# Kernel optimization log

Hardware: AMD Instinct MI355X
Metric: run time of the kernel (lower is better)

Reference implementation:

```python
import jax, jax.numpy as jnp
from jax import lax

D_MODEL = 1024
BATCH = 4
SEQ = 4096
DEPTH = 2

MEM_LEN = 256
D_MIX = D_MODEL
HEAD_DIM = 64
SG_WIDTH = D_MIX // 2
SG_GROUPS = SG_WIDTH // HEAD_DIM
SG_CHUNK = 128
NSA_WIDTH = D_MIX - SG_WIDTH
NSA_HEADS = NSA_WIDTH // HEAD_DIM
NSA_KV_HEADS = 2
NSA_GROUP = NSA_HEADS // NSA_KV_HEADS
KV_WIDTH = NSA_KV_HEADS * HEAD_DIM
N_BRANCH = 3
CMP_BLOCK = 32
CMP_STRIDE = 16
CMP_HIDDEN = 256
SLC_BLOCK = 64
SLC_TOPK = 16
WINDOW = 512
Q_BLOCK = 128
FORCE_SCORE = 1e4
IN_COLS = 2 * SG_WIDTH + NSA_WIDTH + 6 * KV_WIDTH + NSA_HEADS * N_BRANCH
MEM_HEADS = 4
MEM_HEAD_DIM = 128
D_FF = 4 * D_MODEL
EPS = 1e-6


def rms_norm(x, g):
    xf = x.astype(jnp.float32)
    y = xf * lax.rsqrt(jnp.mean(xf * xf, axis=-1, keepdims=True) + EPS)
    return (y * g.astype(jnp.float32)).astype(x.dtype)


def layer_norm(x, g, b):
    xf = x.astype(jnp.float32)
    mu = jnp.mean(xf, axis=-1, keepdims=True)
    xc = xf - mu
    y = xc * lax.rsqrt(jnp.mean(xc * xc, axis=-1, keepdims=True) + EPS)
    return (y * g.astype(jnp.float32) + b.astype(jnp.float32)).astype(x.dtype)


def masked_softmax(s, mask):
    s = jnp.where(mask, s.astype(jnp.float32), -jnp.inf)
    m = jnp.max(s, axis=-1, keepdims=True)
    m = jnp.where(jnp.isfinite(m), m, 0.0)
    e = jnp.exp(s - m)
    d = jnp.sum(e, axis=-1, keepdims=True)
    return e / jnp.where(d > 0, d, 1.0)


def spatial_gating_unit(u, v, ln_g, ln_b, w_s, b_s):
    B, T, _ = u.shape
    v = layer_norm(v, ln_g, ln_b)
    vb = v.reshape(B, T // SG_CHUNK, SG_CHUNK, SG_GROUPS, HEAD_DIM)
    causal = jnp.tril(jnp.ones((SG_CHUNK, SG_CHUNK), dtype=bool))
    w = jnp.where(causal[None], w_s, 0)
    s = jnp.einsum('gts,bcsgd->bctgd', w, vb) + b_s.T[None, None, :, :, None]
    return u * s.reshape(B, T, SG_WIDTH)


def compress_blocks(k, pos, w1, b1, w2, b2):
    B, T, H, d = k.shape
    kc = k.reshape(B, T // CMP_STRIDE, CMP_STRIDE, H, d)
    blocks = jnp.concatenate([kc[:, :-1], kc[:, 1:]], axis=2) + pos[None, None, :, None, :]
    flat = blocks.transpose(0, 1, 3, 2, 4).reshape(B, -1, H, CMP_BLOCK * d)
    h = jax.nn.gelu(flat @ w1 + b1)
    return h @ w2 + b2


def nsa_attention(q, kv, gate_logits, q_norm_g, k_norm_g, cmp_pos, cmp_w1, cmp_b1, cmp_w2, cmp_b2):
    B, T = q.shape[:2]
    H, G, d = NSA_KV_HEADS, NSA_GROUP, HEAD_DIM
    n_cmp = T // CMP_STRIDE - 1
    n_slc = T // SLC_BLOCK
    n_sel = min(SLC_TOPK, n_slc)
    n_qb = T // Q_BLOCK
    scale = HEAD_DIM ** -0.5
    t_pos = jnp.arange(T)

    q = rms_norm(q.reshape(B, T, H, G, d), q_norm_g)
    k_cmp, v_cmp, k_slc, v_slc, k_win, v_win = [
        a.reshape(B, T, H, d) for a in jnp.split(kv, 6, axis=-1)]

    kc = rms_norm(compress_blocks(k_cmp, cmp_pos[0], cmp_w1[0], cmp_b1[0], cmp_w2[0], cmp_b2[0]), k_norm_g[0])
    vc = compress_blocks(v_cmp, cmp_pos[1], cmp_w1[1], cmp_b1[1], cmp_w2[1], cmp_b2[1])
    s_cmp = jnp.einsum('bthgd,bnhd->bhgtn', q, kc) * scale
    cmp_end = jnp.arange(n_cmp) * CMP_STRIDE + CMP_BLOCK - 1
    p_cmp = masked_softmax(s_cmp, cmp_end[None, :] <= t_pos[:, None])
    o_cmp = jnp.einsum('bhgtn,bnhd->bthgd', p_cmp.astype(vc.dtype), vc)

    cs = jnp.arange(n_cmp) * CMP_STRIDE
    ss = jnp.arange(n_slc) * SLC_BLOCK
    overlap = jnp.clip(jnp.minimum(cs[:, None] + CMP_BLOCK, ss[None, :] + SLC_BLOCK)
                       - jnp.maximum(cs[:, None], ss[None, :]), 0, None).astype(jnp.float32) / CMP_BLOCK
    imp = jnp.einsum('bhgtn,nj->bhtj', p_cmp, overlap)
    t_blk = t_pos[:, None] // SLC_BLOCK
    j = jnp.arange(n_slc)[None, :]
    forced = (j == 0) | (j == t_blk) | (j == t_blk - 1)
    imp = jnp.where(forced, FORCE_SCORE, jnp.where(j <= t_blk, imp, -FORCE_SCORE))
    _, sel = lax.top_k(imp, n_sel)

    k_slc = rms_norm(k_slc, k_norm_g[1])
    kb = k_slc.reshape(B, n_slc, SLC_BLOCK, H, d).transpose(0, 3, 1, 2, 4)
    vb = v_slc.reshape(B, n_slc, SLC_BLOCK, H, d).transpose(0, 3, 1, 2, 4)
    qb = q.reshape(B, n_qb, Q_BLOCK, H, G, d).transpose(1, 0, 2, 3, 4, 5)
    sb = sel.reshape(B, H, n_qb, Q_BLOCK, n_sel).transpose(2, 0, 1, 3, 4)
    tb = t_pos.reshape(n_qb, Q_BLOCK)
    bi = jnp.arange(B)[:, None, None, None]
    hi = jnp.arange(H)[None, :, None, None]

    def selected_block(args):
        qc, ic, tc = args
        kg = kb[bi, hi, ic].reshape(B, H, Q_BLOCK, n_sel * SLC_BLOCK, d)
        vg = vb[bi, hi, ic].reshape(B, H, Q_BLOCK, n_sel * SLC_BLOCK, d)
        key_pos = (ic[..., None] * SLC_BLOCK + jnp.arange(SLC_BLOCK)).reshape(B, H, Q_BLOCK, n_sel * SLC_BLOCK)
        mask = (key_pos <= tc[None, None, :, None])[:, :, None]
        s = jnp.einsum('bthgd,bhtmd->bhgtm', qc, kg) * scale
        p = masked_softmax(s, mask)
        return jnp.einsum('bhgtm,bhtmd->bthgd', p.astype(vg.dtype), vg)

    o_slc = lax.map(selected_block, (qb, sb, tb)).transpose(1, 0, 2, 3, 4, 5).reshape(B, T, H, G, d)

    k_win = rms_norm(k_win, k_norm_g[2])
    pad = ((0, 0), (WINDOW, 0), (0, 0), (0, 0))
    kp = jnp.pad(k_win, pad)
    vp = jnp.pad(v_win, pad)
    win_idx = jnp.arange(n_qb)[:, None] * Q_BLOCK + jnp.arange(WINDOW + Q_BLOCK)[None, :]
    kw = kp[:, win_idx]
    vw = vp[:, win_idx]
    qw = q.reshape(B, n_qb, Q_BLOCK, H, G, d)
    s_win = jnp.einsum('bcthgd,bckhd->bhgctk', qw, kw) * scale
    q_abs = tb[:, :, None]
    k_abs = (win_idx - WINDOW)[:, None, :]
    win_mask = (k_abs <= q_abs) & (k_abs > q_abs - WINDOW) & (k_abs >= 0)
    p_win = masked_softmax(s_win, win_mask)
    o_win = jnp.einsum('bhgctk,bckhd->bcthgd', p_win.astype(vw.dtype), vw).reshape(B, T, H, G, d)

    g = jax.nn.sigmoid(gate_logits.astype(jnp.float32)).reshape(B, T, H, G, N_BRANCH).astype(q.dtype)
    o = g[..., 0:1] * o_cmp + g[..., 1:2] * o_slc + g[..., 2:3] * o_win
    return o.reshape(B, T, NSA_WIDTH)


def memory_cross_attention(h, mem, kv_norm_g, w_mq, w_mkv, q_g, k_g, w_mo):
    B, T, _ = h.shape
    M = mem.shape[1]
    q = rms_norm((h @ w_mq).reshape(B, T, MEM_HEADS, MEM_HEAD_DIM), q_g)
    k, v = jnp.split(rms_norm(mem, kv_norm_g) @ w_mkv, 2, axis=-1)
    k = rms_norm(k.reshape(B, M, MEM_HEADS, MEM_HEAD_DIM), k_g)
    v = v.reshape(B, M, MEM_HEADS, MEM_HEAD_DIM)
    s = jnp.einsum('bthd,bmhd->bhtm', q, k) * MEM_HEAD_DIM ** -0.5
    p = jax.nn.softmax(s.astype(jnp.float32), axis=-1).astype(v.dtype)
    o = jnp.einsum('bhtm,bmhd->bthd', p, v).reshape(B, T, MEM_HEADS * MEM_HEAD_DIM)
    return o @ w_mo


def setup_inputs(seed: int = 0) -> dict:
    key = jax.random.key(seed)
    ks = jax.random.split(key, 32)

    def nrm(k, shape, scale):
        return jax.random.normal(k, shape, jnp.float32) * scale

    def gain(k, shape):
        return 1.0 + 0.05 * jax.random.normal(k, shape, jnp.float32)

    L = DEPTH
    return {
        'x': nrm(ks[0], (BATCH, SEQ, D_MODEL), 1.0),
        'mem': nrm(ks[1], (BATCH, MEM_LEN, D_MODEL), 1.0),
        'norm_mix_g': gain(ks[2], (L, D_MODEL)),
        'w_in': nrm(ks[3], (L, D_MODEL, IN_COLS), D_MODEL ** -0.5),
        'sg_ln_g': gain(ks[4], (L, SG_WIDTH)),
        'sg_ln_b': nrm(ks[5], (L, SG_WIDTH), 0.02),
        'sg_w': nrm(ks[6], (L, SG_GROUPS, SG_CHUNK, SG_CHUNK), SG_CHUNK ** -0.5),
        'sg_b': 1.0 + nrm(ks[7], (L, SG_GROUPS, SG_CHUNK), 0.1),
        'q_norm_g': gain(ks[8], (L, HEAD_DIM)),
        'k_norm_g': gain(ks[9], (L, N_BRANCH, HEAD_DIM)),
        'cmp_pos': nrm(ks[10], (L, 2, CMP_BLOCK, HEAD_DIM), 0.5),
        'cmp_w1': nrm(ks[11], (L, 2, CMP_BLOCK * HEAD_DIM, CMP_HIDDEN), (CMP_BLOCK * HEAD_DIM) ** -0.5),
        'cmp_b1': nrm(ks[12], (L, 2, CMP_HIDDEN), 0.02),
        'cmp_w2': nrm(ks[13], (L, 2, CMP_HIDDEN, HEAD_DIM), CMP_HIDDEN ** -0.5),
        'cmp_b2': nrm(ks[14], (L, 2, HEAD_DIM), 0.02),
        'mix_out_g': gain(ks[15], (L, 2, SG_WIDTH)),
        'w_out': nrm(ks[16], (L, D_MIX, D_MODEL), D_MIX ** -0.5),
        'norm_mem_g': gain(ks[17], (L, D_MODEL)),
        'mem_kv_norm_g': gain(ks[18], (L, D_MODEL)),
        'w_mq': nrm(ks[19], (L, D_MODEL, MEM_HEADS * MEM_HEAD_DIM), D_MODEL ** -0.5),
        'w_mkv': nrm(ks[20], (L, D_MODEL, 2 * MEM_HEADS * MEM_HEAD_DIM), D_MODEL ** -0.5),
        'mem_q_norm_g': gain(ks[21], (L, MEM_HEAD_DIM)),
        'mem_k_norm_g': gain(ks[22], (L, MEM_HEAD_DIM)),
        'w_mo': nrm(ks[23], (L, MEM_HEADS * MEM_HEAD_DIM, D_MODEL), (MEM_HEADS * MEM_HEAD_DIM) ** -0.5),
        'norm_ffn_g': gain(ks[24], (L, D_MODEL)),
        'w_ff1': nrm(ks[25], (L, D_MODEL, D_FF), D_MODEL ** -0.5),
        'w_ff2': nrm(ks[26], (L, D_FF, D_MODEL), D_FF ** -0.5),
    }


def reference(x, mem, norm_mix_g, w_in, sg_ln_g, sg_ln_b, sg_w, sg_b, q_norm_g, k_norm_g,
              cmp_pos, cmp_w1, cmp_b1, cmp_w2, cmp_b2, mix_out_g, w_out,
              norm_mem_g, mem_kv_norm_g, w_mq, w_mkv, mem_q_norm_g, mem_k_norm_g, w_mo,
              norm_ffn_g, w_ff1, w_ff2):
    splits = [SG_WIDTH, 2 * SG_WIDTH, 2 * SG_WIDTH + NSA_WIDTH,
              2 * SG_WIDTH + NSA_WIDTH + 6 * KV_WIDTH]
    for l in range(DEPTH):
        h = rms_norm(x, norm_mix_g[l])
        z = h @ w_in[l]
        u, v, q, kv, gl = jnp.split(z, splits, axis=-1)
        a = spatial_gating_unit(jax.nn.gelu(u), jax.nn.gelu(v), sg_ln_g[l], sg_ln_b[l], sg_w[l], sg_b[l])
        b = nsa_attention(q, kv, gl, q_norm_g[l], k_norm_g[l], cmp_pos[l], cmp_w1[l], cmp_b1[l],
                          cmp_w2[l], cmp_b2[l])
        mixed = jnp.concatenate([rms_norm(a, mix_out_g[l, 0]), rms_norm(b, mix_out_g[l, 1])], axis=-1)
        x = x + mixed @ w_out[l]
        x = x + memory_cross_attention(rms_norm(x, norm_mem_g[l]), mem, mem_kv_norm_g[l], w_mq[l],
                                       w_mkv[l], mem_q_norm_g[l], mem_k_norm_g[l], w_mo[l])
        h = rms_norm(x, norm_ffn_g[l])
        x = x + jnp.square(jax.nn.relu(h @ w_ff1[l])) @ w_ff2[l]
    return x
```

## Files before the change

kernel.hip:

```cpp
#include <hip/hip_runtime.h>
#include <hip/hip_cooperative_groups.h>
#include <stdint.h>
#include <math.h>

namespace pg8 {
#define PG8_LAS __attribute__((address_space(3)))
typedef unsigned short bf16_t;
typedef short bf16x8 __attribute__((ext_vector_type(8)));
typedef float f32x4 __attribute__((ext_vector_type(4)));
typedef float f32x2 __attribute__((ext_vector_type(2)));
typedef unsigned u32x4 __attribute__((ext_vector_type(4)));
typedef unsigned u32x2 __attribute__((ext_vector_type(2)));
constexpr int BM = 256, BK = 64, HALF = 128, HTB = HALF * BK * 2, STAGE_BYTES = 8 * HTB, NXCD = 8, WGM = 8;

__host__ __device__ __forceinline__ int lds_byte(int r, int c) { const int st = (r >> 4) * 2 + (c >> 5), rr = r & 15, cc = c & 31, ob = rr * 64 + cc * 2; return st * 1024 + (ob ^ (((ob >> 9) & 1) << 5)); }
__host__ __device__ __forceinline__ void stage_rc(int b, int& R, int& C) { const int st = b / 1024, sb = b % 1024, swz = sb ^ (((sb >> 9) & 1) << 5); R = (st >> 1) * 16 + swz / 64; C = (st & 1) * 32 + (swz % 64) / 2; }
__host__ __device__ __forceinline__ int perm32(int rho) { const int n = rho >> 4, i = rho & 15; return 8 * (i >> 2) + 4 * n + (i & 3); }

struct Unit { int pm, pn; };
struct Gemm { const bf16_t* A; const bf16_t* Bt; int K; int lda; int kstepA; size_t a_s0, a_s1; };
__device__ __forceinline__ Gemm make_gemm(const bf16_t* A, const bf16_t* Bt, int K) { Gemm g; g.A = A; g.Bt = Bt; g.K = K; g.lda = K; g.kstepA = BK * 2; g.a_s0 = (size_t)BM * K * 2; g.a_s1 = 2 * g.a_s0; return g; }

struct StaticOrder {
    int nM, nN, nwg, G, c;
// ... 172 lines not shown
#undef PG8_SB
#undef PG8_STAGE
#undef PG8_LDA
#undef PG8_LDB
#undef PG8_MMA
#undef PG8_WAIT_V
#undef PG8_WAIT_L
#undef PG8_BAR
#undef PG8_SCHED
}
}

#ifndef MK_PROBE_N
#define MK_PROBE_N 0
#endif
#ifndef MK_PROBE_PRO
#define MK_PROBE_PRO 0
#endif
#ifndef MK_PROBE_KIND
#define MK_PROBE_KIND 3
#endif
#ifndef MK_PROBE_PARTS
#define MK_PROBE_PARTS 15
#endif

namespace mk {
using pg8::bf16_t; using pg8::f32x4; using pg8::u32x4; using pg8::u32x2; using pg8::cvt_pk_bf16;
#define LAS __attribute__((address_space(3)))
constexpr int NB = 4, T = 4096, D = 1024, NTOK = NB * T, INC = 2328, INP = 2560, FF = 4096;
constexpr size_t MiB = 1u << 20;
// ... 7 lines not shown
constexpr size_t WS_SM = 229 * MiB;
constexpr size_t WS_GL = WS_SM, WS_KC = WS_SM + 2 * MiB, WS_VC = WS_KC + 256 * 1024, WS_HID = WS_SM + 3 * MiB, WS_MASK = WS_SM + 5 * MiB, WS_MEMB = WS_SM + 6 * MiB, WS_KVM = WS_SM + 8 * MiB, WS_END = WS_SM + 10 * MiB;
constexpr size_t WS_SSQP = 240 * MiB;
static_assert(WS_END <= WS_SSQP && WS_SSQP + 6 * MiB <= 256 * MiB, "ws map");
constexpr int SSQ_MEM_OFF = 6 * NTOK;

struct Args { const float* in[27]; float* out; unsigned char* ws; int ph_lo, ph_hi; };
enum { I_X = 0, I_MEM, I_NMG, I_WIN, I_SGLNG, I_SGLNB, I_SGW, I_SGB, I_QNG, I_KNG, I_CPOS, I_CW1, I_CB1, I_CW2, I_CB2, I_MOG, I_WOUT, I_NMEMG, I_MKVG, I_WMQ, I_WMKV, I_MQG, I_MKG, I_WMO, I_NFG, I_WFF1, I_WFF2 };

__device__ __forceinline__ float bf2f(unsigned short b) { return __uint_as_float((unsigned)b << 16); }
__device__ __forceinline__ float wave_sum(float v) {
#pragma unroll
    for (int o = 1; o < 64; o <<= 1) v += __shfl_xor(v, o);
    return v; }

__device__ __forceinline__ void transpose_item(const float* W, int K, int N, int Npad, const float* gain, bf16_t* WT, LAS float* scr, int item, int lane) {
    const int nblk = Npad / 32, kb = item / nblk, nb = item % nblk, k0 = 64 * kb, n0 = 32 * nb;
    const int nn = n0 + (lane & 31); const int nnc = nn < N ? nn : N - 1; const float keep = nn < N ? 1.f : 0.f;
    const float* src = W + (size_t)(k0 + (lane >> 5)) * N + nnc;
    float v[32];
#pragma unroll
    for (int i = 0; i < 32; ++i) v[i] = src[(size_t)(2 * i) * N];
#pragma unroll
    for (int i = 0; i < 32; ++i) scr[(2 * i + (lane >> 5)) * 33 + (lane & 31)] = v[i] * keep;
    asm volatile("s_waitcnt lgkmcnt(0)" ::: "memory");
    const int c = lane & 7;
    f32x4 g0 = {1.f, 1.f, 1.f, 1.f}, g1 = {1.f, 1.f, 1.f, 1.f};
    if (gain) { g0 = *(const f32x4*)(gain + k0 + 8 * c); g1 = *(const f32x4*)(gain + k0 + 8 * c + 4); }
#pragma unroll
    for (int j = 0; j < 4; ++j) { const int n = (lane >> 3) + 8 * j; const LAS float* sp = scr + (8 * c) * 33 + n;
        u32x4 o; o.x = cvt_pk_bf16(sp[0 * 33] * g0[0], sp[1 * 33] * g0[1]); o.y = cvt_pk_bf16(sp[2 * 33] * g0[2], sp[3 * 33] * g0[3]); o.z = cvt_pk_bf16(sp[4 * 33] * g1[0], sp[5 * 33] * g1[1]); o.w = cvt_pk_bf16(sp[6 * 33] * g1[2], sp[7 * 33] * g1[3]);
        *(u32x4*)(WT + (size_t)(n0 + n) * K + k0 + 8 * c) = o; }
    asm volatile("s_waitcnt lgkmcnt(0)" ::: "memory");
}

constexpr int CV_IN = 16 * 80, CV_OUT = 16 * 32, CV_MQ = 16 * 16, CV_MKV = 16 * 32, CV_MO = 8 * 32, CV_FF1 = 16 * 128, CV_FF2 = 64 * 32, CV_C1 = 32 * 8, CV_C2 = 4 * 2;
constexpr int CV_TR = CV_IN + CV_OUT + CV_MQ + CV_MKV + CV_MO + CV_FF1 + CV_FF2 + 2 * CV_C1 + 2 * CV_C2, CV_B1 = 64, CV_SG = 1024, CONV_ITEMS = CV_TR + CV_B1 + CV_SG;
__device__ __forceinline__ void convert_layer(const Args& a, int l, int it_lo, int it_hi, int gwl, int ngwl, LAS float* scr, int lane_) {
    unsigned char* ws = a.ws; unsigned char* wl = ws + WS_W + l * W_LAYER;
#pragma unroll 1
    for (int it = it_lo + gwl; it < it_hi; it += ngwl) {
        int r = it; int lane = lane_; asm volatile("" : "+v"(lane));
        if (r < CV_IN) { transpose_item(a.in[I_WIN] + (size_t)l * 1024 * INC, 1024, INC, INP, a.in[I_NMG] + l * 1024, (bf16_t*)(wl + W_IN), scr, r, lane); continue; } r -= CV_IN;
        if (r < CV_OUT) { transpose_item(a.in[I_WOUT] + (size_t)l * 1024 * 1024, 1024, 1024, 1024, a.in[I_MOG] + l * 1024, (bf16_t*)(wl + W_OUT), scr, r, lane); continue; } r -= CV_OUT;
        if (r < CV_MQ) { transpose_item(a.in[I_WMQ] + (size_t)l * 1024 * 512, 1024, 512, 512, a.in[I_NMEMG] + l * 1024, (bf16_t*)(wl + W_MQ), scr, r, lane); continue; } r -= CV_MQ;
        if (r < CV_MKV) { transpose_item(a.in[I_WMKV] + (size_t)l * 1024 * 1024, 1024, 1024, 1024, a.in[I_MKVG] + l * 1024, (bf16_t*)(wl + W_MKV), scr, r, lane); continue; } r -= CV_MKV;
        if (r < CV_MO) { transpose_item(a.in[I_WMO] + (size_t)l * 512 * 1024, 512, 1024, 1024, (const float*)nullptr, (bf16_t*)(wl + W_MO), scr, r, lane); continue; } r -= CV_MO;
        if (r < CV_FF1) { transpose_item(a.in[I_WFF1] + (size_t)l * 1024 * 4096, 1024, 4096, 4096, a.in[I_NFG] + l * 1024, (bf16_t*)(wl + W_FF1), scr, r, lane); continue; } r -= CV_FF1;
        if (r < CV_FF2) { transpose_item(a.in[I_WFF2] + (size_t)l * 4096 * 1024, 4096, 1024, 1024, (const float*)nullptr, (bf16_t*)(wl + W_FF2), scr, r, lane); continue; } r -= CV_FF2;
        if (r < 2 * CV_C1) { const int kv = r / CV_C1; transpose_item(a.in[I_CW1] + (size_t)(l * 2 + kv) * 2048 * 256, 2048, 256, 256, (const float*)nullptr, (bf16_t*)(wl + W_C1 + (size_t)kv * 256 * 2048 * 2), scr, r % CV_C1, lane); continue; } r -= 2 * CV_C1;
        if (r < 2 * CV_C2) { const int kv = r / CV_C2; transpose_item(a.in[I_CW2] + (size_t)(l * 2 + kv) * 256 * 64, 256, 64, 64, (const float*)nullptr, (bf16_t*)(wl + W_C2 + (size_t)kv * 64 * 256 * 2), scr, r % CV_C2, lane); continue; } r -= 2 * CV_C2;
        if (r < CV_B1) {
            const int lk = l * 2 + (r >> 5), j0 = (r & 31) * 8; const float* W1 = a.in[I_CW1] + (size_t)lk * 2048 * 256 + j0; const float* pos = a.in[I_CPOS] + (size_t)lk * 2048;
            float acc[8];
#pragma unroll
            for (int e = 0; e < 8; ++e) acc[e] = 0.f;
#pragma unroll 8
            for (int i = 0; i < 32; ++i) { const int k = i * 64 + lane; const float p = pos[k]; const f32x4 w0 = *(const f32x4*)(W1 + (size_t)k * 256), w1 = *(const f32x4*)(W1 + (size_t)k * 256 + 4);
#pragma unroll
                for (int e = 0; e < 4; ++e) { acc[e] += p * w0[e]; acc[4 + e] += p * w1[e]; } }
#pragma unroll
            for (int e = 0; e < 8; ++e) acc[e] = wave_sum(acc[e]);
            if (lane == 0) { float* dst = (float*)(wl + W_B1P) + (lk & 1) * 256 + j0;
#pragma unroll
                for (int e = 0; e < 8; ++e) dst[e] = acc[e] + a.in[I_CB1][lk * 256 + j0 + e]; }
// ... 96 lines not shown
#pragma unroll
          for (int e = 0; e < 4; ++e) { v[2 * e] = __uint_as_float(w[e] << 16); v[2 * e + 1] = __uint_as_float(w[e] & 0xffff0000u); }
          float ss = 0.f;
#pragma unroll
          for (int e = 0; e < 8; ++e) ss += v[e] * v[e];
          ss += __shfl_xor(ss, 1); ss += __shfl_xor(ss, 2); ss += __shfl_xor(ss, 4);
          const float rs = rsqrtf(ss * (1.f / 64.f) + 1e-6f);
          u32x4 o; o[0] = cvt_pk_bf16(v[0] * rs * gk0[0], v[1] * rs * gk0[1]); o[1] = cvt_pk_bf16(v[2] * rs * gk0[2], v[3] * rs * gk0[3]); o[2] = cvt_pk_bf16(v[4] * rs * gk1[0], v[5] * rs * gk1[1]); o[3] = cvt_pk_bf16(v[6] * rs * gk1[2], v[7] * rs * gk1[3]);
          if (lane < 32) *((u32x4*)(KV + (size_t)tt * 768 + br * 256) + (lane & 15)) = o; } }
}
__device__ __forceinline__ void cmp2_tile(const bf16_t* HIDt, const bf16_t* w2t, const float* b2, const float* kg0, bf16_t* OUT) {
    int tid_ = threadIdx.x; asm volatile("" : "+v"(tid_)); const int lane = tid_ & 63, wave = __builtin_amdgcn_readfirstlane(tid_ >> 6), r32 = lane & 31, hi = lane >> 5; const int row = wave * 32 + r32;
    f32x16 acc[2];
#pragma unroll
    for (int r = 0; r < 16; ++r) { acc[0][r] = 0.f; acc[1][r] = 0.f; }
    bf16x8 bfr[16];
#pragma unroll
    for (int ks = 0; ks < 16; ++ks) bfr[ks] = *(const bf16x8*)(HIDt + (size_t)row * 256 + ks * 16 + hi * 8);
#pragma unroll
    for (int ks = 0; ks < 16; ++ks) { const bf16x8 a0 = *(const bf16x8*)(w2t + (size_t)r32 * 256 + ks * 16 + hi * 8), a1 = *(const bf16x8*)(w2t + (size_t)(32 + r32) * 256 + ks * 16 + hi * 8);
        acc[0] = MFMA32(a0, bfr[ks], acc[0]); acc[1] = MFMA32(a1, bfr[ks], acc[1]); }
    float ss = 0.f;
#pragma unroll
    for (int h = 0; h < 2; ++h)
#pragma unroll
        for (int r = 0; r < 16; ++r) { const float v = acc[h][r] + b2[32 * h + crow(r, hi)]; acc[h][r] = v; ss += v * v; }
    if (kg0) { ss += __shfl_xor(ss, 32); const float rs = rsqrtf(ss * (1.f / 64.f) + 1e-6f);
#pragma unroll
        for (int h = 0; h < 2; ++h)
#pragma unroll
            for (int r = 0; r < 16; ++r) acc[h][r] *= rs * kg0[32 * h + crow(r, hi)]; }
    const float keep = row == 255 ? 0.f : 1.f;
#pragma unroll
    for (int h = 0; h < 2; ++h)
#pragma unroll
        for (int a4 = 0; a4 < 4; ++a4) { u32x2 w; w.x = cvt_pk_bf16(acc[h][4 * a4] * keep, acc[h][4 * a4 + 1] * keep); w.y = cvt_pk_bf16(acc[h][4 * a4 + 2] * keep, acc[h][4 * a4 + 3] * keep); *(u32x2*)(OUT + (size_t)row * 64 + 32 * h + 8 * a4 + 4 * hi) = w; }
}

constexpr int SG_STAT = 0, SG_SSQ = 1024, SG_VN = 5120;
__device__ __forceinline__ void sgu_unit(LAS unsigned char* lds, int unit, const bf16_t* U, const bf16_t* Vb, const bf16_t* Wsg, const float* lng, const float* lnb, const float* sgb, bf16_t* MIX) {
    int tid_ = threadIdx.x; asm volatile("" : "+v"(tid_)); const int tid = tid_, lane = tid & 63, g = __builtin_amdgcn_readfirstlane(tid >> 6), r32 = lane & 31, hi = lane >> 5;
    const int tok0 = unit * 128;
    LAS float* STAT = (LAS float*)(lds + SG_STAT); LAS float* SSQA = (LAS float*)(lds + SG_SSQ);
    { const int tl = tid >> 2, part = tid & 3; const u32x4* p = (const u32x4*)(Vb + (size_t)(tok0 + tl) * 512 + part * 128); float s = 0.f, s2 = 0.f;
#pragma unroll 4
      for (int i = 0; i < 16; ++i) { const u32x4 w = p[i];
#pragma unroll
          for (int e = 0; e < 4; ++e) { const float a = __uint_as_float(w[e] << 16), b = __uint_as_float(w[e] & 0xffff0000u); s += a + b; s2 += a * a + b * b; } }
      s += __shfl_xor(s, 1); s += __shfl_xor(s, 2); s2 += __shfl_xor(s2, 1); s2 += __shfl_xor(s2, 2);
      if (part == 0) { const float mu = s * (1.f / 512.f); const float var = fmaxf(s2 * (1.f / 512.f) - mu * mu, 0.f); STAT[tl * 2] = mu; STAT[tl * 2 + 1] = rsqrtf(var + 1e-6f); }
      }
    __syncthreads();
    LAS unsigned char* VN = lds + SG_VN + g * 16384;
    { const int piece = lane & 7; float gg[8], bb[8];
#pragma unroll
      for (int i = 0; i < 8; ++i) { gg[i] = lng[g * 64 + piece * 8 + i]; bb[i] = lnb[g * 64 + piece * 8 + i]; }
#pragma unroll 4
      for (int it = 0; it < 16; ++it) { const int row = it * 8 + (lane >> 3); const u32x4 w = *(const u32x4*)(Vb + (size_t)(tok0 + row) * 512 + g * 64 + piece * 8); const float mu = STAT[row * 2], rs = STAT[row * 2 + 1]; u32x4 o;
#pragma unroll
          for (int e = 0; e < 4; ++e) { const float a = (__uint_as_float(w[e] << 16) - mu) * rs * gg[2 * e] + bb[2 * e], b = (__uint_as_float(w[e] & 0xffff0000u) - mu) * rs * gg[2 * e + 1] + bb[2 * e + 1]; o[e] = cvt_pk_bf16(a, b); }
          *(LAS u32x4*)(VN + (piece >> 2) * 8192 + row * 64 + (piece & 3) * 16) = o; } }
    asm volatile("s_waitcnt lgkmcnt(0)" ::: "memory");
    f32x16 acc[2][4];
#pragma unroll
    for (int dh = 0; dh < 2; ++dh)
#pragma unroll
        for (int mt = 0; mt < 4; ++mt)
#pragma unroll
            for (int r = 0; r < 16; ++r) acc[dh][mt][r] = 0.f;
    const LAS char* vb = (const LAS char*)VN + ((lane >> 4) & 1) * 32 + (lane & 3) * 8 + (4 * hi + ((lane & 15) >> 2)) * 64;
    const bf16_t* wrow = Wsg + ((size_t)g * 128 + r32) * 128 + 8 * hi;
#pragma unroll
    for (int ks = 0; ks < 8; ++ks) { bf16x8 vf[2];
#pragma unroll
        for (int dh = 0; dh < 2; ++dh) { const s16x4 lo = vtr(vb + dh * 8192 + ks * 1024), hh = vtr(vb + dh * 8192 + ks * 1024 + 512); vf[dh] = VFRAG(lo, hh); }
#pragma unroll
        for (int mt = 0; mt < 4; ++mt) { if (ks <= 2 * mt + 1) { const bf16x8 wf = *(const bf16x8*)(wrow + (size_t)mt * 32 * 128 + ks * 16);
                acc[0][mt] = MFMA32(vf[0], wf, acc[0][mt]); acc[1][mt] = MFMA32(vf[1], wf, acc[1][mt]); } } }
#pragma unroll
    for (int mt = 0; mt < 4; ++mt) { const int t = mt * 32 + r32; const float bias = sgb[g * 128 + t]; const bf16_t* up = U + (size_t)(tok0 + t) * 512 + g * 64 + 4 * hi; float ss = 0.f;
#pragma unroll
        for (int dh = 0; dh < 2; ++dh)
#pragma unroll
            for (int a4 = 0; a4 < 4; ++a4) { const u32x2 w = *(const u32x2*)(up + dh * 32 + a4 * 8);
                const float u0 = __uint_as_float(w.x << 16), u1 = __uint_as_float(w.x & 0xffff0000u), u2 = __uint_as_float(w.y << 16), u3 = __uint_as_float(w.y & 0xffff0000u);
                float x0 = u0 * (acc[dh][mt][4 * a4] + bias), x1 = u1 * (acc[dh][mt][4 * a4 + 1] + bias), x2 = u2 * (acc[dh][mt][4 * a4 + 2] + bias), x3 = u3 * (acc[dh][mt][4 * a4 + 3] + bias);
                acc[dh][mt][4 * a4] = x0; acc[dh][mt][4 * a4 + 1] = x1; acc[dh][mt][4 * a4 + 2] = x2; acc[dh][mt][4 * a4 + 3] = x3; ss += (x0 * x0 + x1 * x1) + (x2 * x2 + x3 * x3); }
        ss += __shfl_xor(ss, 32); if (hi == 0) SSQA[g * 128 + t] = ss; }
    __syncthreads();
#pragma unroll
    for (int mt = 0; mt < 4; ++mt) { const int t = mt * 32 + r32; float sa = 0.f;
#pragma unroll
        for (int w8 = 0; w8 < 8; ++w8) sa += SSQA[w8 * 128 + t];
// ... 368 lines not shown
            const unsigned tg = og / nx;
            if (og + 1u == (tg + 1u) * nx) xb_add(&bar[XB_TOPGEN], 1u);
            else XB_SPIN(xb_ld(&bar[XB_TOPGEN]) == tg, bar);
            __builtin_amdgcn_fence(__ATOMIC_ACQUIRE, "agent");
            xb_add(&bar[XB_XGEN(b.x)], 1u);
            asm volatile("s_waitcnt vmcnt(0)" ::: "memory");
        } else {
            XB_SPIN(xb_ld(&bar[XB_XGEN(b.x)]) == gen, bar);
            __builtin_amdgcn_fence(__ATOMIC_ACQUIRE, "agent");
            asm volatile("s_waitcnt vmcnt(0)" ::: "memory");
        }
    }
    __syncthreads();
}
constexpr size_t CTL_BAR_BYTE = 704 * 1024;
constexpr int LDS_ST_OFF = 147456 - 64;

template <bool PROBE>
__device__ __forceinline__ void do_phase(const int p, const int l, const Args& args, LAS unsigned char* lds, const int G, const int bx, const int NGW) {
    unsigned char* ws = args.ws; float* xout = args.out; asm volatile("" : "+s"(ws), "+s"(xout));
    int tidp = threadIdx.x; asm volatile("" : "+v"(tidp)); const int lane = tidp & 63, wave = __builtin_amdgcn_readfirstlane(tidp >> 6), gw = bx * 8 + wave; (void)lane; (void)gw; (void)NGW;
    float* ctl = (float*)(ws + WS_CTL); bf16_t* XB = (bf16_t*)(ws + WS_XB); float* ssqp = (float*)(ws + WS_SSQP);
    unsigned char* wl = ws + WS_W + l * W_LAYER;
    if (p == 0) {
        pg8::Gemm g = pg8::make_gemm(XB, (const bf16_t*)(wl + W_IN), 1024); pg8::StaticOrder S; S.init(NTOK, INP, G, bx);
        pg8::EpiInProj E{(bf16_t*)(ws + WS_U), (bf16_t*)(ws + WS_V), (bf16_t*)(ws + WS_Q), (bf16_t*)(ws + WS_KV), (float*)(ws + WS_GL), ssqp + (size_t)(l == 0 ? 0 : 3) * NTOK * 16};
        pg8::gemm_phase<pg8::EpiInProj, pg8::StaticOrder, true>(lds, g, S, E);
    } else if (p == 1) {
      for (int vb = bx; vb < 256; vb += G) {
        if (vb < 16) { const int kv = vb >> 3, pm = vb & 7;
            pg8::Gemm g; g.A = (const bf16_t*)(ws + WS_KV) + kv * 128; g.Bt = (const bf16_t*)(wl + W_C1 + (size_t)kv * 256 * 2048 * 2); g.K = 2048; g.lda = 16 * 768; g.kstepA = 768 * 2; g.a_s0 = 64 * 2; g.a_s1 = (size_t)T * 768 * 2;
            pg8::OneUnit S{1, {pm, 0}};
            bf16_t* hid = (bf16_t*)(ws + WS_HID) + (size_t)kv * 2048 * 256;
            pg8::EpiBf16G<1> E{hid, 256, (const float*)(wl + W_B1P) + kv * 256, nullptr, 0.f, 1};
            pg8::gemm_phase<pg8::EpiBf16G<1>, pg8::OneUnit, true>(lds, g, S, E);
            asm volatile("s_waitcnt vmcnt(0)" ::: "memory"); __syncthreads();
            cmp2_tile(hid + (size_t)pm * 256 * 256, (const bf16_t*)(wl + W_C2) + (size_t)kv * 64 * 256, args.in[I_CB2] + l * 128 + kv * 64, kv == 0 ? args.in[I_KNG] + l * 192 : (const float*)nullptr,
                      (bf16_t*)(ws + (kv ? WS_VC : WS_KC)) + (size_t)pm * 256 * 64);
        } else if (vb < 32) { const int i = vb - 16;
            pg8::Gemm g = pg8::make_gemm((const bf16_t*)(ws + WS_MEMB), (const bf16_t*)(wl + W_MKV), 1024); pg8::OneUnit S{1, {i >> 2, i & 3}};
            pg8::EpiBf16G<0> E{(bf16_t*)(ws + WS_KVM), 1024, nullptr, ctl + SSQ_MEM_OFF, 1.f / 1024.f, 1};
            pg8::gemm_phase<pg8::EpiBf16G<0>, pg8::OneUnit, true>(lds, g, S, E);
        } else if (vb < 160) {
            sgu_unit(lds, vb - 32, (const bf16_t*)(ws + WS_U), (const bf16_t*)(ws + WS_V), (const bf16_t*)(wl + W_SG), args.in[I_SGLNG] + l * 512, args.in[I_SGLNB] + l * 512, args.in[I_SGB] + l * 1024, (bf16_t*)(ws + WS_MIX));
        } else {
            for (int t = (vb - 160) * 8 + wave; t < NTOK; t += 4 * 768) tokprep4((bf16_t*)(ws + WS_Q), (bf16_t*)(ws + WS_KV), args.in[I_QNG] + l * 64, args.in[I_KNG] + l * 192, t, 768, lane);
            if (l == 0 && !PROBE) convert_layer(args, 1, 0, CONV_SPLIT, (vb - 160) * 8 + wave, 96 * 8, (LAS float*)(lds + wave * 16384), lane);
        } }
    } else if (p == 3) {
        for (int r = gw; r < 4096; r += NGW) memk_norm_item((bf16_t*)(ws + WS_KVM), args.in[I_MKG] + l * 128, r, lane);
        for (int i = bx; i < 256; i += G) { const int b = (i & 7) >> 1, idx = (i >> 3) * 2 + (i & 1);
            attn_unit<15>(lds, b, 127 - idx, (const bf16_t*)(ws + WS_Q), (const bf16_t*)(ws + WS_KV), (const bf16_t*)(ws + WS_KC), (const bf16_t*)(ws + WS_VC), (const float*)(ws + WS_GL), (bf16_t*)(ws + WS_MIX));
            attn_unit<15>(lds, b, idx, (const bf16_t*)(ws + WS_Q), (const bf16_t*)(ws + WS_KV), (const bf16_t*)(ws + WS_KC), (const bf16_t*)(ws + WS_VC), (const float*)(ws + WS_GL), (bf16_t*)(ws + WS_MIX)); }
    } else if (p == 6) {
        for (int i = bx; i < 256; i += G) { const int b = (i & 7) >> 1, rest = (i >> 3) * 2 + (i & 1);
            memattn_unit(lds, b, rest >> 4, rest & 15, (const bf16_t*)(ws + WS_QM), (const bf16_t*)(ws + WS_KVM), args.in[I_MQG] + l * 128, (bf16_t*)(ws + WS_OM)); }
    } else if (p == 4) {
        pg8::Gemm g = pg8::make_gemm((const bf16_t*)(ws + WS_MIX), (const bf16_t*)(wl + W_OUT), 1024); pg8::StaticOrder S; S.init(NTOK, 1024, G, bx);
        pg8::EpiResid E{nullptr, XB, ssqp + (size_t)(PROBE ? 1 : l * 3 + 1) * NTOK * 16};
        pg8::gemm_phase<pg8::EpiResid, pg8::StaticOrder, true>(lds, g, S, E);
    } else if (p == 5) {
        pg8::Gemm g = pg8::make_gemm(XB, (const bf16_t*)(wl + W_MQ), 1024); pg8::StaticOrder S; S.init(NTOK, 512, G, bx);
// ... 55 lines not shown

}

#ifndef MK_FUSED
#define MK_FUSED 1
#endif
extern "C" void kernel_launch(void* const* d_in, const int* in_sizes, int n_in, void* d_out, int out_size, void* d_ws, size_t ws_size, hipStream_t stream) {
    using namespace mk;
    static int grid = 0;
    if (!grid) { (void)hipFuncSetAttribute((const void*)mega, hipFuncAttributeMaxDynamicSharedMemorySize, LDS_BYTES);
        int dev = 0, cus = 0, per_cu = 0; (void)hipGetDevice(&dev); (void)hipDeviceGetAttribute(&cus, hipDeviceAttributeMultiprocessorCount, dev);
        (void)hipOccupancyMaxActiveBlocksPerMultiprocessor(&per_cu, (const void*)mega, 512, LDS_BYTES);
        grid = cus * (per_cu < 1 ? 1 : per_cu); if (grid > 256) grid = 256; }
    Args a{}; for (int i = 0; i < 27; ++i) a.in[i] = (const float*)d_in[i]; a.out = (float*)d_out; a.ws = (unsigned char*)d_ws;
#if MK_FUSED
    (void)hipMemsetAsync((unsigned char*)d_ws + WS_CTL + CTL_BAR_BYTE, 0, XCD_BAR_WORDS * 4, stream);
    a.ph_lo = 0; a.ph_hi = 21; void* kargs[] = {&a};
    (void)hipLaunchCooperativeKernel((const void*)mega, dim3(grid), dim3(512), kargs, LDS_BYTES, stream);
#else
    for (int ph = 0; ph < 21; ++ph) { a.ph_lo = ph; a.ph_hi = ph + 1; hipLaunchKernelGGL(mega, dim3(grid), dim3(512), LDS_BYTES, stream, a); }
#endif
}
```

Measured before the change: 1.439 ms.

## Split compression MLP GEMM across K halves with flag-synchronized partial sums

The compressed-block MLP work in phase 1 is split so that each (kv, pm) tile is handled by two blocks, each covering half of the K dimension and half of the hidden width. The second MLP layer is fused into a new epilogue that exchanges partial results through a workspace buffer and an epoch flag in global memory. Work-unit ranges for the other roles are shifted to make room, and the SGU and compression loops gain register prefetching of weights and inputs. This aims to shorten the critical path of the formerly serial 16 blocks, at the cost of a spin-wait between paired blocks and a larger memset of the control region.

```diff
diff --git a/kernel.hip b/kernel.hip
--- a/kernel.hip
+++ b/kernel.hip
@@ -210,6 +210,9 @@
 #ifndef MK_PROBE_N
 #define MK_PROBE_N 0
 #endif
+#ifndef MK_P1_ROLES
+#define MK_P1_ROLES 15
+#endif
 #ifndef MK_PROBE_PRO
 #define MK_PROBE_PRO 0
 #endif
@@ -247,13 +250,14 @@
     for (int o = 1; o < 64; o <<= 1) v += __shfl_xor(v, o);
     return v; }
 
-__device__ __forceinline__ void transpose_item(const float* W, int K, int N, int Npad, const float* gain, bf16_t* WT, LAS float* scr, int item, int lane) {
+__device__ __forceinline__ void transpose_item(const float* W, int K, int N, int Npad, const float* gain, bf16_t* WT, LAS float* scr, int item, int lane, int ld = 0) {
+    if (ld == 0) ld = N;
     const int nblk = Npad / 32, kb = item / nblk, nb = item % nblk, k0 = 64 * kb, n0 = 32 * nb;
     const int nn = n0 + (lane & 31); const int nnc = nn < N ? nn : N - 1; const float keep = nn < N ? 1.f : 0.f;
-    const float* src = W + (size_t)(k0 + (lane >> 5)) * N + nnc;
+    const float* src = W + (size_t)(k0 + (lane >> 5)) * ld + nnc;
     float v[32];
 #pragma unroll
-    for (int i = 0; i < 32; ++i) v[i] = src[(size_t)(2 * i) * N];
+    for (int i = 0; i < 32; ++i) v[i] = src[(size_t)(2 * i) * ld];
 #pragma unroll
     for (int i = 0; i < 32; ++i) scr[(2 * i + (lane >> 5)) * 33 + (lane & 31)] = v[i] * keep;
     asm volatile("s_waitcnt lgkmcnt(0)" ::: "memory");
@@ -281,7 +285,10 @@
         if (r < CV_MO) { transpose_item(a.in[I_WMO] + (size_t)l * 512 * 1024, 512, 1024, 1024, (const float*)nullptr, (bf16_t*)(wl + W_MO), scr, r, lane); continue; } r -= CV_MO;
         if (r < CV_FF1) { transpose_item(a.in[I_WFF1] + (size_t)l * 1024 * 4096, 1024, 4096, 4096, a.in[I_NFG] + l * 1024, (bf16_t*)(wl + W_FF1), scr, r, lane); continue; } r -= CV_FF1;
         if (r < CV_FF2) { transpose_item(a.in[I_WFF2] + (size_t)l * 4096 * 1024, 4096, 1024, 1024, (const float*)nullptr, (bf16_t*)(wl + W_FF2), scr, r, lane); continue; } r -= CV_FF2;
-        if (r < 2 * CV_C1) { const int kv = r / CV_C1; transpose_item(a.in[I_CW1] + (size_t)(l * 2 + kv) * 2048 * 256, 2048, 256, 256, (const float*)nullptr, (bf16_t*)(wl + W_C1 + (size_t)kv * 256 * 2048 * 2), scr, r % CV_C1, lane); continue; } r -= 2 * CV_C1;
+        if (r < 2 * CV_C1) {
+            const int kv = r / CV_C1, r2 = r % CV_C1, sub = r2 >> 6, half = sub >> 1, tb = sub & 1;
+            transpose_item(a.in[I_CW1] + (size_t)(l * 2 + kv) * 2048 * 256 + (size_t)tb * 1024 * 256 + half * 128, 1024, 128, 128, (const float*)nullptr,
+                           (bf16_t*)(wl + W_C1 + (size_t)kv * 512 * 1024 * 2) + (size_t)(half * 256 + tb * 128) * 1024, scr, r2 & 63, lane, 256); continue; } r -= 2 * CV_C1;
         if (r < 2 * CV_C2) { const int kv = r / CV_C2; transpose_item(a.in[I_CW2] + (size_t)(l * 2 + kv) * 256 * 64, 256, 64, 64, (const float*)nullptr, (bf16_t*)(wl + W_C2 + (size_t)kv * 64 * 256 * 2), scr, r % CV_C2, lane); continue; } r -= 2 * CV_C2;
         if (r < CV_B1) {
             const int lk = l * 2 + (r >> 5), j0 = (r & 31) * 8; const float* W1 = a.in[I_CW1] + (size_t)lk * 2048 * 256 + j0; const float* pos = a.in[I_CPOS] + (size_t)lk * 2048;
@@ -408,22 +415,30 @@
     f32x16 acc[2];
 #pragma unroll
     for (int r = 0; r < 16; ++r) { acc[0][r] = 0.f; acc[1][r] = 0.f; }
-    bf16x8 bfr[16];
+    bf16x8 bfr[16], a0[8], a1[8];
 #pragma unroll
     for (int ks = 0; ks < 16; ++ks) bfr[ks] = *(const bf16x8*)(HIDt + (size_t)row * 256 + ks * 16 + hi * 8);
 #pragma unroll
-    for (int ks = 0; ks < 16; ++ks) { const bf16x8 a0 = *(const bf16x8*)(w2t + (size_t)r32 * 256 + ks * 16 + hi * 8), a1 = *(const bf16x8*)(w2t + (size_t)(32 + r32) * 256 + ks * 16 + hi * 8);
-        acc[0] = MFMA32(a0, bfr[ks], acc[0]); acc[1] = MFMA32(a1, bfr[ks], acc[1]); }
+    for (int half = 0; half < 2; ++half) {
+#pragma unroll
+        for (int k8 = 0; k8 < 8; ++k8) { const int ks = half * 8 + k8; a0[k8] = *(const bf16x8*)(w2t + (size_t)r32 * 256 + ks * 16 + hi * 8); a1[k8] = *(const bf16x8*)(w2t + (size_t)(32 + r32) * 256 + ks * 16 + hi * 8); }
+#pragma unroll
+        for (int k8 = 0; k8 < 8; ++k8) { acc[0] = MFMA32(a0[k8], bfr[half * 8 + k8], acc[0]); acc[1] = MFMA32(a1[k8], bfr[half * 8 + k8], acc[1]); } }
+    float bv[2][16], gv[2][16];
+#pragma unroll
+    for (int h = 0; h < 2; ++h)
+#pragma unroll
+        for (int r = 0; r < 16; ++r) { bv[h][r] = b2[32 * h + crow(r, hi)]; gv[h][r] = kg0 ? kg0[32 * h + crow(r, hi)] : 1.f; }
     float ss = 0.f;
 #pragma unroll
     for (int h = 0; h < 2; ++h)
 #pragma unroll
-        for (int r = 0; r < 16; ++r) { const float v = acc[h][r] + b2[32 * h + crow(r, hi)]; acc[h][r] = v; ss += v * v; }
+        for (int r = 0; r < 16; ++r) { const float v = acc[h][r] + bv[h][r]; acc[h][r] = v; ss += v * v; }
     if (kg0) { ss += __shfl_xor(ss, 32); const float rs = rsqrtf(ss * (1.f / 64.f) + 1e-6f);
 #pragma unroll
         for (int h = 0; h < 2; ++h)
 #pragma unroll
-            for (int r = 0; r < 16; ++r) acc[h][r] *= rs * kg0[32 * h + crow(r, hi)]; }
+            for (int r = 0; r < 16; ++r) acc[h][r] *= rs * gv[h][r]; }
     const float keep = row == 255 ? 0.f : 1.f;
 #pragma unroll
     for (int h = 0; h < 2; ++h)
@@ -449,8 +464,11 @@
     { const int piece = lane & 7; float gg[8], bb[8];
 #pragma unroll
       for (int i = 0; i < 8; ++i) { gg[i] = lng[g * 64 + piece * 8 + i]; bb[i] = lnb[g * 64 + piece * 8 + i]; }
-#pragma unroll 4
-      for (int it = 0; it < 16; ++it) { const int row = it * 8 + (lane >> 3); const u32x4 w = *(const u32x4*)(Vb + (size_t)(tok0 + row) * 512 + g * 64 + piece * 8); const float mu = STAT[row * 2], rs = STAT[row * 2 + 1]; u32x4 o;
+      u32x4 wv[16];
+#pragma unroll
+      for (int it = 0; it < 16; ++it) wv[it] = *(const u32x4*)(Vb + (size_t)(tok0 + it * 8 + (lane >> 3)) * 512 + g * 64 + piece * 8);
+#pragma unroll
+      for (int it = 0; it < 16; ++it) { const int row = it * 8 + (lane >> 3); const u32x4 w = wv[it]; const float mu = STAT[row * 2], rs = STAT[row * 2 + 1]; u32x4 o;
 #pragma unroll
           for (int e = 0; e < 4; ++e) { const float a = (__uint_as_float(w[e] << 16) - mu) * rs * gg[2 * e] + bb[2 * e], b = (__uint_as_float(w[e] & 0xffff0000u) - mu) * rs * gg[2 * e + 1] + bb[2 * e + 1]; o[e] = cvt_pk_bf16(a, b); }
           *(LAS u32x4*)(VN + (piece >> 2) * 8192 + row * 64 + (piece & 3) * 16) = o; } }
@@ -464,13 +482,18 @@
             for (int r = 0; r < 16; ++r) acc[dh][mt][r] = 0.f;
     const LAS char* vb = (const LAS char*)VN + ((lane >> 4) & 1) * 32 + (lane & 3) * 8 + (4 * hi + ((lane & 15) >> 2)) * 64;
     const bf16_t* wrow = Wsg + ((size_t)g * 128 + r32) * 128 + 8 * hi;
+    bf16x8 wf[2][4];
+#pragma unroll
+    for (int mt = 0; mt < 4; ++mt) wf[0][mt] = *(const bf16x8*)(wrow + (size_t)mt * 32 * 128);
 #pragma unroll
     for (int ks = 0; ks < 8; ++ks) { bf16x8 vf[2];
+        if (ks < 7) {
+#pragma unroll
+            for (int mt = 0; mt < 4; ++mt) if (ks + 1 <= 2 * mt + 1) wf[(ks + 1) & 1][mt] = *(const bf16x8*)(wrow + (size_t)mt * 32 * 128 + (ks + 1) * 16); }
 #pragma unroll
         for (int dh = 0; dh < 2; ++dh) { const s16x4 lo = vtr(vb + dh * 8192 + ks * 1024), hh = vtr(vb + dh * 8192 + ks * 1024 + 512); vf[dh] = VFRAG(lo, hh); }
 #pragma unroll
-        for (int mt = 0; mt < 4; ++mt) { if (ks <= 2 * mt + 1) { const bf16x8 wf = *(const bf16x8*)(wrow + (size_t)mt * 32 * 128 + ks * 16);
-                acc[0][mt] = MFMA32(vf[0], wf, acc[0][mt]); acc[1][mt] = MFMA32(vf[1], wf, acc[1][mt]); } } }
+        for (int mt = 0; mt < 4; ++mt) { if (ks <= 2 * mt + 1) { acc[0][mt] = MFMA32(vf[0], wf[ks & 1][mt], acc[0][mt]); acc[1][mt] = MFMA32(vf[1], wf[ks & 1][mt], acc[1][mt]); } } }
 #pragma unroll
     for (int mt = 0; mt < 4; ++mt) { const int t = mt * 32 + r32; const float bias = sgb[g * 128 + t]; const bf16_t* up = U + (size_t)(tok0 + t) * 512 + g * 64 + 4 * hi; float ss = 0.f;
 #pragma unroll
@@ -869,7 +892,83 @@
     __syncthreads();
 }
 constexpr size_t CTL_BAR_BYTE = 704 * 1024;
+constexpr size_t CTL_FLAG_BYTE = 720 * 1024;
 constexpr int LDS_ST_OFF = 147456 - 64;
+
+struct EpiCmp {
+    static constexpr bool PERM = false, AFTER_DRAIN = true;
+    const float* b1p; const bf16_t* w2t; const float* b2; const float* kg0; bf16_t* OUT; float* PART; unsigned* flag; unsigned epoch; int half;
+    __device__ __forceinline__ void fused(f32x4 (&acc)[2][2][4][2], const pg8::Unit&, int wr, int wc, int fr, int fq, LAS unsigned char* lds, int wid, int lane) const {
+        LAS float* PB = (LAS float*)lds;
+        LAS unsigned char* HB = lds;
+#pragma unroll
+        for (int ai = 0; ai < 2; ++ai)
+#pragma unroll
+            for (int m = 0; m < 4; ++m) { const int row = ai * 128 + wr * 64 + m * 16 + fr;
+#pragma unroll
+                for (int n = 0; n < 2; ++n) *(LAS f32x4*)(PB + row * 132 + wc * 32 + n * 16 + 4 * fq) = acc[ai][1][m][n]; }
+        __syncthreads();
+        u32x2 hv[2][4][2];
+#pragma unroll
+        for (int ai = 0; ai < 2; ++ai)
+#pragma unroll
+            for (int m = 0; m < 4; ++m) { const int row = ai * 128 + wr * 64 + m * 16 + fr;
+#pragma unroll
+                for (int n = 0; n < 2; ++n) { const int col = wc * 32 + n * 16 + 4 * fq; f32x4 pb = {0.f, 0.f, 0.f, 0.f}; if (row < 255) pb = *(const LAS f32x4*)(PB + (row + 1) * 132 + col);
+                    const f32x4 bb = *(const f32x4*)(b1p + half * 128 + col); const f32x4 v = acc[ai][0][m][n] + pb + bb;
+                    hv[ai][m][n].x = cvt_pk_bf16(pg8::gelu_tanh(v[0]), pg8::gelu_tanh(v[1])); hv[ai][m][n].y = cvt_pk_bf16(pg8::gelu_tanh(v[2]), pg8::gelu_tanh(v[3])); } }
+        __syncthreads();
+#pragma unroll
+        for (int ai = 0; ai < 2; ++ai)
+#pragma unroll
+            for (int m = 0; m < 4; ++m) { const int row = ai * 128 + wr * 64 + m * 16 + fr;
+#pragma unroll
+                for (int n = 0; n < 2; ++n) *(LAS u32x2*)(HB + row * 272 + (wc * 32 + n * 16 + 4 * fq) * 2) = hv[ai][m][n]; }
+        __syncthreads();
+        const int r32 = lane & 31, hi = lane >> 5, row = wid * 32 + r32;
+        bf16x8 a0[8], a1[8], bf[8];
+#pragma unroll
+        for (int ks = 0; ks < 8; ++ks) { a0[ks] = *(const bf16x8*)(w2t + (size_t)r32 * 256 + half * 128 + ks * 16 + hi * 8); a1[ks] = *(const bf16x8*)(w2t + (size_t)(32 + r32) * 256 + half * 128 + ks * 16 + hi * 8);
+            bf[ks] = *(const LAS bf16x8*)(HB + row * 272 + (ks * 16 + hi * 8) * 2); }
+        f32x16 o2[2];
+#pragma unroll
+        for (int r = 0; r < 16; ++r) { o2[0][r] = 0.f; o2[1][r] = 0.f; }
+#pragma unroll
+        for (int ks = 0; ks < 8; ++ks) { o2[0] = MFMA32(a0[ks], bf[ks], o2[0]); o2[1] = MFMA32(a1[ks], bf[ks], o2[1]); }
+        float* pp = PART + (size_t)row * 64 + 4 * hi;
+        if (half == 1) {
+#pragma unroll
+            for (int h = 0; h < 2; ++h)
+#pragma unroll
+                for (int a4 = 0; a4 < 4; ++a4) *(f32x4*)(pp + 32 * h + 8 * a4) = (f32x4){o2[h][4 * a4], o2[h][4 * a4 + 1], o2[h][4 * a4 + 2], o2[h][4 * a4 + 3]};
+            asm volatile("s_waitcnt vmcnt(0)" ::: "memory"); __syncthreads();
+            if (threadIdx.x == 0) { __builtin_amdgcn_fence(__ATOMIC_RELEASE, "agent"); asm volatile("s_waitcnt vmcnt(0)" ::: "memory"); __hip_atomic_store(flag, epoch, __ATOMIC_RELAXED, __HIP_MEMORY_SCOPE_AGENT); }
+            return; }
+        if (wid == 0) { unsigned sp = 0;
+            while ((unsigned)__builtin_amdgcn_readfirstlane(__hip_atomic_load(flag, __ATOMIC_RELAXED, __HIP_MEMORY_SCOPE_AGENT)) < epoch) { __builtin_amdgcn_s_sleep(2); if (++sp > (1u << 22)) break; }
+            __builtin_amdgcn_fence(__ATOMIC_ACQUIRE, "agent"); asm volatile("s_waitcnt vmcnt(0)" ::: "memory"); }
+        __syncthreads();
+        float ss = 0.f;
+#pragma unroll
+        for (int h = 0; h < 2; ++h)
+#pragma unroll
+            for (int a4 = 0; a4 < 4; ++a4) { const f32x4 pv = *(const f32x4*)(pp + 32 * h + 8 * a4); const f32x4 bv = *(const f32x4*)(b2 + 32 * h + 8 * a4 + 4 * hi);
+#pragma unroll
+                for (int e = 0; e < 4; ++e) { const float v = o2[h][4 * a4 + e] + pv[e] + bv[e]; o2[h][4 * a4 + e] = v; ss += v * v; } }
+        if (kg0) { ss += __shfl_xor(ss, 32); const float rs = rsqrtf(ss * (1.f / 64.f) + 1e-6f);
+#pragma unroll
+            for (int h = 0; h < 2; ++h)
+#pragma unroll
+                for (int a4 = 0; a4 < 4; ++a4) { const f32x4 gv = *(const f32x4*)(kg0 + 32 * h + 8 * a4 + 4 * hi);
+#pragma unroll
+                    for (int e = 0; e < 4; ++e) o2[h][4 * a4 + e] *= rs * gv[e]; } }
+        const float keep = row == 255 ? 0.f : 1.f;
+#pragma unroll
+        for (int h = 0; h < 2; ++h)
+#pragma unroll
+            for (int a4 = 0; a4 < 4; ++a4) { u32x2 w; w.x = cvt_pk_bf16(o2[h][4 * a4] * keep, o2[h][4 * a4 + 1] * keep); w.y = cvt_pk_bf16(o2[h][4 * a4 + 2] * keep, o2[h][4 * a4 + 3] * keep); *(u32x2*)(OUT + (size_t)row * 64 + 32 * h + 8 * a4 + 4 * hi) = w; }
+    }
+};
 
 template <bool PROBE>
 __device__ __forceinline__ void do_phase(const int p, const int l, const Args& args, LAS unsigned char* lds, const int G, const int bx, const int NGW) {
@@ -883,24 +982,22 @@
         pg8::gemm_phase<pg8::EpiInProj, pg8::StaticOrder, true>(lds, g, S, E);
     } else if (p == 1) {
       for (int vb = bx; vb < 256; vb += G) {
-        if (vb < 16) { const int kv = vb >> 3, pm = vb & 7;
-            pg8::Gemm g; g.A = (const bf16_t*)(ws + WS_KV) + kv * 128; g.Bt = (const bf16_t*)(wl + W_C1 + (size_t)kv * 256 * 2048 * 2); g.K = 2048; g.lda = 16 * 768; g.kstepA = 768 * 2; g.a_s0 = 64 * 2; g.a_s1 = (size_t)T * 768 * 2;
-            pg8::OneUnit S{1, {pm, 0}};
-            bf16_t* hid = (bf16_t*)(ws + WS_HID) + (size_t)kv * 2048 * 256;
-            pg8::EpiBf16G<1> E{hid, 256, (const float*)(wl + W_B1P) + kv * 256, nullptr, 0.f, 1};
-            pg8::gemm_phase<pg8::EpiBf16G<1>, pg8::OneUnit, true>(lds, g, S, E);
-            asm volatile("s_waitcnt vmcnt(0)" ::: "memory"); __syncthreads();
-            cmp2_tile(hid + (size_t)pm * 256 * 256, (const bf16_t*)(wl + W_C2) + (size_t)kv * 64 * 256, args.in[I_CB2] + l * 128 + kv * 64, kv == 0 ? args.in[I_KNG] + l * 192 : (const float*)nullptr,
-                      (bf16_t*)(ws + (kv ? WS_VC : WS_KC)) + (size_t)pm * 256 * 64);
-        } else if (vb < 32) { const int i = vb - 16;
+        if (PROBE && !((MK_P1_ROLES >> (vb < 32 ? 0 : vb < 48 ? 1 : vb < 176 ? 2 : 3)) & 1)) continue;
+        if (vb < 32) { const int kv = vb >> 4, pm = (vb >> 1) & 7, half = vb & 1;
+            pg8::Gemm g; g.A = (const bf16_t*)(ws + WS_KV) + kv * 128; g.Bt = (const bf16_t*)(wl + W_C1 + (size_t)kv * 512 * 1024 * 2); g.K = 1024; g.lda = 16 * 768; g.kstepA = 768 * 2; g.a_s0 = 64 * 2; g.a_s1 = (size_t)T * 768 * 2;
+            pg8::OneUnit S{1, {pm, half}};
+            EpiCmp E{(const float*)(wl + W_B1P) + kv * 256, (const bf16_t*)(wl + W_C2) + (size_t)kv * 64 * 256, args.in[I_CB2] + l * 128 + kv * 64, kv == 0 ? args.in[I_KNG] + l * 192 : (const float*)nullptr,
+                     (bf16_t*)(ws + (kv ? WS_VC : WS_KC)) + (size_t)pm * 256 * 64, (float*)(ws + WS_HID) + (size_t)(kv * 8 + pm) * 256 * 64, (unsigned*)(ws + WS_CTL + CTL_FLAG_BYTE) + (kv * 8 + pm) * 64, (unsigned)(l + 1), half};
+            pg8::gemm_phase<EpiCmp, pg8::OneUnit, false>(lds, g, S, E);
+        } else if (vb < 48) { const int i = vb - 32;
             pg8::Gemm g = pg8::make_gemm((const bf16_t*)(ws + WS_MEMB), (const bf16_t*)(wl + W_MKV), 1024); pg8::OneUnit S{1, {i >> 2, i & 3}};
             pg8::EpiBf16G<0> E{(bf16_t*)(ws + WS_KVM), 1024, nullptr, ctl + SSQ_MEM_OFF, 1.f / 1024.f, 1};
             pg8::gemm_phase<pg8::EpiBf16G<0>, pg8::OneUnit, true>(lds, g, S, E);
-        } else if (vb < 160) {
-            sgu_unit(lds, vb - 32, (const bf16_t*)(ws + WS_U), (const bf16_t*)(ws + WS_V), (const bf16_t*)(wl + W_SG), args.in[I_SGLNG] + l * 512, args.in[I_SGLNB] + l * 512, args.in[I_SGB] + l * 1024, (bf16_t*)(ws + WS_MIX));
+        } else if (vb < 176) {
+            sgu_unit(lds, vb - 48, (const bf16_t*)(ws + WS_U), (const bf16_t*)(ws + WS_V), (const bf16_t*)(wl + W_SG), args.in[I_SGLNG] + l * 512, args.in[I_SGLNB] + l * 512, args.in[I_SGB] + l * 1024, (bf16_t*)(ws + WS_MIX));
         } else {
-            for (int t = (vb - 160) * 8 + wave; t < NTOK; t += 4 * 768) tokprep4((bf16_t*)(ws + WS_Q), (bf16_t*)(ws + WS_KV), args.in[I_QNG] + l * 64, args.in[I_KNG] + l * 192, t, 768, lane);
-            if (l == 0 && !PROBE) convert_layer(args, 1, 0, CONV_SPLIT, (vb - 160) * 8 + wave, 96 * 8, (LAS float*)(lds + wave * 16384), lane);
+            for (int t = (vb - 176) * 8 + wave; t < NTOK; t += 4 * 640) tokprep4((bf16_t*)(ws + WS_Q), (bf16_t*)(ws + WS_KV), args.in[I_QNG] + l * 64, args.in[I_KNG] + l * 192, t, 640, lane);
+            if (l == 0 && !PROBE) convert_layer(args, 1, 0, CONV_SPLIT, (vb - 176) * 8 + wave, 80 * 8, (LAS float*)(lds + wave * 16384), lane);
         } }
     } else if (p == 3) {
         for (int r = gw; r < 4096; r += NGW) memk_norm_item((bf16_t*)(ws + WS_KVM), args.in[I_MKG] + l * 128, r, lane);
@@ -986,7 +1083,7 @@
         grid = cus * (per_cu < 1 ? 1 : per_cu); if (grid > 256) grid = 256; }
     Args a{}; for (int i = 0; i < 27; ++i) a.in[i] = (const float*)d_in[i]; a.out = (float*)d_out; a.ws = (unsigned char*)d_ws;
 #if MK_FUSED
-    (void)hipMemsetAsync((unsigned char*)d_ws + WS_CTL + CTL_BAR_BYTE, 0, XCD_BAR_WORDS * 4, stream);
+    (void)hipMemsetAsync((unsigned char*)d_ws + WS_CTL + CTL_BAR_BYTE, 0, 20 * 1024, stream);
     a.ph_lo = 0; a.ph_hi = 21; void* kargs[] = {&a};
     (void)hipLaunchCooperativeKernel((const void*)mega, dim3(grid), dim3(512), kargs, LDS_BYTES, stream);
 #else
```

Measured after the change: 1.407 ms. 1.02x faster.
